# Kernel tuning notes

Measured on AMD Instinct MI355X. Metric: run time of the kernel, lower is better.

Reference implementation:

```python
"""Hybrid decoder trunk (Hymba-style parallel head groups) with two causal token mixers.

Each layer is a single mixer sub-layer with DeepNorm post-normalisation and adaLN conditioning:
    shift, scale, gate = split(SiLU(c) @ W_ada + b_ada)
    h   = x * (1 + scale) + shift                           # modulated (already normalised) stream
    P   = h @ W_in  -> [uA | vA | zA | q | k | vB | zB]     # single combined input projection
    yA  = chunked gMLP spatial gating unit (8 groups, 128-position causal chunks)
    yB  = stick-breaking attention (8 heads, strictly causal, 128-query blocks)
    y   = concat(SiLU(zA) * yA, SiLU(zB) * yB) @ W_out       # single output projection
    x   = LayerNorm(alpha * x + gate * y),  alpha = (2*DEPTH)^(1/4)
Inputs: x (BATCH, SEQ, D_MODEL) f32, c (BATCH, D_MODEL) f32, per-layer weights stacked on a DEPTH axis.
Output: (BATCH, SEQ, D_MODEL).
"""
import math
import jax, jax.numpy as jnp
from jax import lax
import numpy as np

D_MODEL = 1024
BATCH = 8
SEQ = 2048
DEPTH = 1

D_MIX = D_MODEL
D_A = D_MIX // 2
D_B = D_MIX - D_A
N_GROUPS_A = 8
GROUP_DIM_A = D_A // N_GROUPS_A
HEAD_DIM = 64
N_HEADS_B = D_B // HEAD_DIM
CHUNK = 128
Q_BLOCK = 128
D_IN_PROJ = 3 * D_A + 4 * D_B
LN_EPS = 1e-5
DEEPNORM_ALPHA = (2.0 * DEPTH) ** 0.25
DEEPNORM_BETA = (8.0 * DEPTH) ** -0.25


def layer_norm(x, g, b):
    xf = x.astype(jnp.float32)
    mu = jnp.mean(xf, axis=-1, keepdims=True)
    var = jnp.mean(jnp.square(xf - mu), axis=-1, keepdims=True)
    y = (xf - mu) * lax.rsqrt(var + LN_EPS) * g.astype(jnp.float32) + b.astype(jnp.float32)
    return y.astype(x.dtype)


def chunked_sgu(u, v, ln_g, ln_b, w_s, b_s):
    """gMLP spatial gating within causal chunks of CHUNK positions.
    u, v: (B, S, D_A) after GELU; w_s: (G, CHUNK, CHUNK); b_s: (G, CHUNK)."""
    bsz, seq, _ = u.shape
    n_chunks = seq // CHUNK
    v = layer_norm(v, ln_g, ln_b)
    v = v.reshape(bsz, n_chunks, CHUNK, N_GROUPS_A, GROUP_DIM_A)
    causal = jnp.tril(jnp.ones((CHUNK, CHUNK), dtype=bool))
    w = jnp.where(causal[None], w_s, 0.0).astype(v.dtype)
    mixed = jnp.einsum('gts,bnsgc->bntgc', w, v) + b_s.T[None, None, :, :, None]
    return u * mixed.reshape(bsz, seq, D_A)


def stick_breaking_attention(q, k, v):
    """Strictly causal stick-breaking attention.
    q, k, v: (B, H, S, Dh). A[t,s] = sigmoid(z_ts) * prod_{s<j<t} (1 - sigmoid(z_tj))."""
    bsz, n_heads, seq, dh = q.shape
    n_blocks = seq // Q_BLOCK
    scale = 1.0 / math.sqrt(dh)
    q_blocks = q.reshape(bsz, n_heads, n_blocks, Q_BLOCK, dh).transpose(2, 0, 1, 3, 4)
    s_pos = jnp.arange(seq)

    def one_block(args):
        qb, blk = args
        z = jnp.einsum('bhtd,bhsd->bhts', qb, k).astype(jnp.float32) * scale
        t_pos = blk * Q_BLOCK + jnp.arange(Q_BLOCK)
        causal = s_pos[None, :] < t_pos[:, None]
        log_beta = jax.nn.log_sigmoid(z)
        log_1m_beta = jnp.where(causal, -jax.nn.softplus(z), 0.0)
        log_stick = lax.cumsum(log_1m_beta, axis=3, reverse=True) - log_1m_beta
        a = jnp.where(causal, jnp.exp(log_beta + log_stick), 0.0).astype(v.dtype)
        return jnp.einsum('bhts,bhsd->bhtd', a, v)

    out = lax.map(one_block, (q_blocks, jnp.arange(n_blocks)))
    return out.transpose(1, 0, 3, 2, 4).reshape(bsz, seq, n_heads * dh)


def setup_inputs(seed: int = 0) -> dict:
    key = jax.random.key(seed)
    ks = jax.random.split(key, 12)
    f32 = jnp.float32
    x = jax.random.normal(ks[0], (BATCH, SEQ, D_MODEL), f32)
    c = jax.random.normal(ks[1], (BATCH, D_MODEL), f32)
    w_ada = jax.random.normal(ks[2], (DEPTH, D_MODEL, 3 * D_MODEL), f32) * (0.5 * D_MODEL ** -0.5)
    b_ada = jax.random.normal(ks[3], (DEPTH, 3 * D_MODEL), f32) * 0.02
    w_in = jax.random.normal(ks[4], (DEPTH, D_MODEL, D_IN_PROJ), f32) * D_MODEL ** -0.5
    sgu_ln_g = 1.0 + 0.05 * jax.random.normal(ks[5], (DEPTH, D_A), f32)
    sgu_ln_b = 0.02 * jax.random.normal(ks[6], (DEPTH, D_A), f32)
    w_spatial = jax.random.normal(ks[7], (DEPTH, N_GROUPS_A, CHUNK, CHUNK), f32) * CHUNK ** -0.5
    b_spatial = 1.0 + 0.1 * jax.random.normal(ks[8], (DEPTH, N_GROUPS_A, CHUNK), f32)
    w_out = jax.random.normal(ks[9], (DEPTH, D_MIX, D_MODEL), f32) * (DEEPNORM_BETA * D_MIX ** -0.5)
    ln_g = 1.0 + 0.05 * jax.random.normal(ks[10], (DEPTH, D_MODEL), f32)
    ln_b = 0.02 * jax.random.normal(ks[11], (DEPTH, D_MODEL), f32)
    return {"x": x, "c": c, "w_ada": w_ada, "b_ada": b_ada, "w_in": w_in,
            "sgu_ln_g": sgu_ln_g, "sgu_ln_b": sgu_ln_b, "w_spatial": w_spatial,
            "b_spatial": b_spatial, "w_out": w_out, "ln_g": ln_g, "ln_b": ln_b}


def reference(x, c, w_ada, b_ada, w_in, sgu_ln_g, sgu_ln_b, w_spatial, b_spatial, w_out, ln_g, ln_b):
    bsz, seq, _ = x.shape
    split_points = np.cumsum([D_A, D_A, D_A, D_B, D_B, D_B])
    silu_c = jax.nn.silu(c)
    for layer in range(DEPTH):
        mod = silu_c @ w_ada[layer] + b_ada[layer]
        shift, scale, gate = jnp.split(mod, 3, axis=-1)
        h = x * (1.0 + scale[:, None, :]) + shift[:, None, :]

        proj = h @ w_in[layer]
        u_a, v_a, z_a, q, k, v_b, z_b = jnp.split(proj, split_points, axis=-1)

        y_a = chunked_sgu(jax.nn.gelu(u_a), jax.nn.gelu(v_a), sgu_ln_g[layer], sgu_ln_b[layer],
                          w_spatial[layer], b_spatial[layer])

        def heads(t):
            return t.reshape(bsz, seq, N_HEADS_B, HEAD_DIM).transpose(0, 2, 1, 3)
        y_b = stick_breaking_attention(heads(q), heads(k), heads(v_b))

        y = jnp.concatenate([jax.nn.silu(z_a) * y_a, jax.nn.silu(z_b) * y_b], axis=-1)
        y = y @ w_out[layer]

        x = layer_norm(DEEPNORM_ALPHA * x + gate[:, None, :] * y, ln_g[layer], ln_b[layer])
    return x
```

## Files before the change

### kernel.hip

```cpp
#include <hip/hip_runtime.h>
#include <hip/hip_cooperative_groups.h>
#include <cstdint>
#include <cstdio>
namespace cg = cooperative_groups;

#ifndef MODE
#define MODE 0
#endif

typedef unsigned short bf16_t;
typedef short bf16x8 __attribute__((ext_vector_type(8)));
typedef _Float16 f16x8 __attribute__((ext_vector_type(8)));
typedef float f32x4 __attribute__((ext_vector_type(4)));
typedef float f32x16 __attribute__((ext_vector_type(16)));
typedef unsigned u32x2 __attribute__((ext_vector_type(2)));
typedef unsigned u32x4 __attribute__((ext_vector_type(4)));

constexpr int D_MODEL = 1024, BATCH = 8, SEQ = 2048, NTOK = BATCH * SEQ;
constexpr int NPROJ = 3584, CHUNK = 128, NGRP = 8, NHEAD = 8;
constexpr int C_U = 0, C_V = 512, C_ZA = 1024, C_Q = 1536, C_K = 2048, C_VB = 2560, C_ZB = 3072;
constexpr float LN_EPS = 1e-5f;
constexpr float ALPHA = 1.189207115002721f;
constexpr float LOG2E = 1.4426950408889634f;
constexpr float QSCALE = 0.125f * LOG2E;
// ... 130 lines not shown
    float* tb = (float*)(lds + 49152);
    {   const int n4 = tid & 15, kk = tid >> 4;
        f32x4 v0, v1; int tile = blockIdx.x;
        auto tile_src = [&](int tl, const float*& W, bf16_t*& Wt, int& N, int& k0, int& n0) {
            if (tl < 896) { W = p.w_in; Wt = (bf16_t*)(p.ws + OFF_WIN); N = NPROJ; k0 = (tl / 56) * 64; n0 = (tl % 56) * 64; }
            else { const int t2 = tl - 896; W = p.w_out; Wt = (bf16_t*)(p.ws + OFF_WOUT); N = D_MODEL; k0 = (t2 / 16) * 64; n0 = (t2 % 16) * 64; } };
        if (tile < 896 + 256) { const float* W; bf16_t* Wt; int N, k0, n0; tile_src(tile, W, Wt, N, k0, n0);
            v0 = __builtin_nontemporal_load((const f32x4*)(W + (size_t)(k0 + kk) * N + n0 + n4 * 4)); v1 = __builtin_nontemporal_load((const f32x4*)(W + (size_t)(k0 + kk + 32) * N + n0 + n4 * 4)); }
        for (; tile < 896 + 256; tile += gridDim.x) {
            const float* W; bf16_t* Wt; int N, k0, n0; tile_src(tile, W, Wt, N, k0, n0);
            tb[kk * 65 + n4 * 4 + 0] = v0[0]; tb[kk * 65 + n4 * 4 + 1] = v0[1]; tb[kk * 65 + n4 * 4 + 2] = v0[2]; tb[kk * 65 + n4 * 4 + 3] = v0[3];
            tb[(kk + 32) * 65 + n4 * 4 + 0] = v1[0]; tb[(kk + 32) * 65 + n4 * 4 + 1] = v1[1]; tb[(kk + 32) * 65 + n4 * 4 + 2] = v1[2]; tb[(kk + 32) * 65 + n4 * 4 + 3] = v1[3];
            __syncthreads();
            const int nt2 = tile + gridDim.x;
            if (nt2 < 896 + 256) { const float* W2; bf16_t* Wt2; int N2, k02, n02; tile_src(nt2, W2, Wt2, N2, k02, n02);
                v0 = __builtin_nontemporal_load((const f32x4*)(W2 + (size_t)(k02 + kk) * N2 + n02 + n4 * 4)); v1 = __builtin_nontemporal_load((const f32x4*)(W2 + (size_t)(k02 + kk + 32) * N2 + n02 + n4 * 4)); }
            { const int n = tid >> 3, ks = tid & 7; u32x4 o;
              o[0] = cvt_pk_bf16(tb[(ks * 8 + 0) * 65 + n], tb[(ks * 8 + 1) * 65 + n]); o[1] = cvt_pk_bf16(tb[(ks * 8 + 2) * 65 + n], tb[(ks * 8 + 3) * 65 + n]);
              o[2] = cvt_pk_bf16(tb[(ks * 8 + 4) * 65 + n], tb[(ks * 8 + 5) * 65 + n]); o[3] = cvt_pk_bf16(tb[(ks * 8 + 6) * 65 + n], tb[(ks * 8 + 7) * 65 + n]);
              *(u32x4*)(Wt + (size_t)(n0 + n) * D_MODEL + k0 + ks * 8) = o; }
            __syncthreads();
        }
    }
    bf16_t* wsp = (bf16_t*)(p.ws + OFF_WSP);
    for (int i = blockIdx.x * NT + tid; i < NGRP * CHUNK * CHUNK / 8; i += gridDim.x * NT) {
        const int e = i * 8, t = (e >> 7) & 127, s0 = e & 127;
        const f32x4 a = *(const f32x4*)(p.w_sp + e), b = *(const f32x4*)(p.w_sp + e + 4);
        float v[8] = {a[0], a[1], a[2], a[3], b[0], b[1], b[2], b[3]};
#pragma unroll
        for (int j = 0; j < 8; ++j) v[j] = (s0 + j <= t) ? v[j] : 0.f;
        u32x4 o; o[0] = cvt_pk_bf16(v[0], v[1]); o[1] = cvt_pk_bf16(v[2], v[3]); o[2] = cvt_pk_bf16(v[4], v[5]); o[3] = cvt_pk_bf16(v[6], v[7]);
        *(u32x4*)(wsp + e) = o;
    }
}

__device__ void p_hconv(const Params& p) {
    const float* mod = (const float*)(p.ws + OFF_MOD); bf16_t* hb = (bf16_t*)(p.ws + OFF_HB);
    int tid = threadIdx.x; asm volatile("" : "+v"(tid));
    const size_t stride = (size_t)gridDim.x * NT, total = (size_t)NTOK * D_MODEL / 8;
    for (size_t i0 = (size_t)blockIdx.x * NT + tid; i0 < total; i0 += 4 * stride) {
        f32x4 x0[4], x1[4];
#pragma unroll
        for (int u = 0; u < 4; ++u) { const size_t i = i0 + u * stride; if (i < total) { x0[u] = __builtin_nontemporal_load((const f32x4*)(p.x + i * 8)); x1[u] = __builtin_nontemporal_load((const f32x4*)(p.x + i * 8 + 4)); } }
#pragma unroll
        for (int u = 0; u < 4; ++u) { const size_t i = i0 + u * stride; if (i < total) {
            const size_t e = i * 8; const int col = (int)(e & 1023); const int b = (int)(e >> 21);
            const f32x4 sh0 = *(const f32x4*)(mod + b * 3072 + col), sh1 = *(const f32x4*)(mod + b * 3072 + col + 4);
            const f32x4 sc0 = *(const f32x4*)(mod + b * 3072 + 1024 + col), sc1 = *(const f32x4*)(mod + b * 3072 + 1024 + col + 4);
            const f32x4 h0 = x0[u] * (1.0f + sc0) + sh0, h1 = x1[u] * (1.0f + sc1) + sh1;
            u32x4 o; o[0] = cvt_pk_bf16(h0[0], h0[1]); o[1] = cvt_pk_bf16(h0[2], h0[3]); o[2] = cvt_pk_bf16(h1[0], h1[1]); o[3] = cvt_pk_bf16(h1[2], h1[3]);
            *(u32x4*)(hb + e) = o; } }
    }
}

constexpr int BM = 256, BK = 64, HALF = 128, NXCD = 8, WGM = 8, HT = HALF * BK;
__device__ __forceinline__ int lds_byte(int r, int c) { int st = (r >> 4) * 2 + (c >> 5), rr = r & 15, cc = c & 31, ob = rr * 64 + cc * 2; return st * 1024 + (ob ^ (((ob >> 9) & 1) << 5)); }
__device__ __forceinline__ void stage_rc(int b, int& R, int& C) { int st = b / 1024, sb = b % 1024, swz = sb ^ (((sb >> 9) & 1) << 5); R = (st >> 1) * 16 + swz / 64; C = (st & 1) * 32 + (swz % 64) / 2; }

struct TileOrder {
    int nM, nN, nwg, G, c;
    __device__ void init(int M, int N, int G_, int c_) { nM = M / BM; nN = N / BM; nwg = nM * nN; G = G_; c = c_; }
    __device__ bool next(int i, int& pm, int& pn) const { const long L = (long)i * G + c; if (L >= nwg) return false; map((int)L, pm, pn); return true; }
    __device__ void map(int L, int& pm, int& pn) const {
        int wgid = L; { const int q = nwg / NXCD, r = nwg % NXCD, xcd = wgid % NXCD, off = wgid / NXCD; wgid = (xcd < r ? xcd * (q + 1) : r * (q + 1) + (xcd - r) * q) + off; }
        const int nig = WGM * nN, gid = wgid / nig, fm = gid * WGM, gsz = (nM - fm) < WGM ? (nM - fm) : WGM;
        pm = fm + ((wgid % nig) % gsz); pn = (wgid % nig) / gsz;
    }
};

__device__ __forceinline__ void gemm_tile(const bf16_t* __restrict__ A, const bf16_t* __restrict__ Bt, const int K, const int brow, const int bcol, bf16_t* shm, f32x4 (&acc)[2][2][4][2], const bool half = false) {
#define SA(b, h) (shm + ((b) * 2 + (h)) * HT)
#define SB(b, h) (shm + (4 + (b) * 2 + (h)) * HT)
#define STAGE(P, BASE, br, kt) do { const char* _gb = (const char*)(BASE) + ((size_t)(br) * K + (size_t)(kt) * BK) * 2; \
    for (int _i = 0; _i < 2; ++_i) { int _b = gtx * 16 + _i * 8192; \
      __builtin_amdgcn_global_load_lds((const unsigned*)(_gb + soff[_i]), (__attribute__((address_space(3))) unsigned*)((char*)(P) + _b), 16, 0, 0); } } while (0)
#define LDA(dst, b, h) for (int m = 0; m < 4; ++m) for (int k = 0; k < 2; ++k) \
    dst[m][k] = *reinterpret_cast<const bf16x8*>((char*)SA(b, h) + lds_byte(wr * 64 + m * 16 + fr, k * 32 + fq * 8))
#define LDB(dst, b, h) for (int n = 0; n < 2; ++n) for (int k = 0; k < 2; ++k) \
    dst[n][k] = *reinterpret_cast<const bf16x8*>((char*)SB(b, h) + lds_byte(wc * 32 + n * 16 + fr, k * 32 + fq * 8))
#define MMA(ai, bj, At_, Bt_) do { __builtin_amdgcn_s_setprio(1); \
    for (int m = 0; m < 4; ++m) for (int n = 0; n < 2; ++n) for (int k = 0; k < 2; ++k) \
      acc[ai][bj][m][n] = __builtin_amdgcn_mfma_f32_16x16x32_bf16(Bt_[n][k], At_[m][k], acc[ai][bj][m][n], 0, 0, 0); \
    __builtin_amdgcn_s_setprio(0); } while (0)
#define WAIT_V(n) asm volatile("s_waitcnt vmcnt(" #n ")" ::: "memory")
#define WAIT_L(n) asm volatile("s_waitcnt lgkmcnt(" #n ")" ::: "memory")
#define BAR __builtin_amdgcn_s_barrier()
#define SCHED __builtin_amdgcn_sched_barrier(0)
    int gtx = threadIdx.x; asm volatile("" : "+v"(gtx));
    const int wid = gtx >> 6, lane = gtx & 63, wr = __builtin_amdgcn_readfirstlane(wid >> 2), wc = wid & 3, fr = lane & 15, fq = lane >> 4;
#pragma unroll
    for (int a = 0; a < 2; ++a)
#pragma unroll
        for (int b = 0; b < 2; ++b)
#pragma unroll
            for (int m = 0; m < 4; ++m)
#pragma unroll
                for (int n = 0; n < 2; ++n) acc[a][b][m][n] = (f32x4){0.f, 0.f, 0.f, 0.f};
    bf16x8 At[4][2], B0[2][2], B1[2][2];
    unsigned soff[2];
    for (int _i = 0; _i < 2; ++_i) { int _r, _c; stage_rc(gtx * 16 + _i * 8192, _r, _c); soff[_i] = (unsigned)(_r * K + _c) * 2u; }
    const int nt = K / BK;
    STAGE(SB(0, 0), Bt, bcol, 0); STAGE(SA(0, 0), A, brow, 0);
    STAGE(SB(0, 1), Bt, bcol + HALF, 0); STAGE(SA(0, 1), A, brow + HALF, 0);
    if (wr == 1) BAR;
    WAIT_V(4); BAR;
    STAGE(SB(1, 0), Bt, bcol, 1); STAGE(SA(1, 0), A, brow, 1); STAGE(SB(1, 1), Bt, bcol + HALF, 1);
    WAIT_V(6); BAR;
    for (int t = 0; t < nt - 2; t += 2) {
        LDB(B0, 0, 0); SCHED; LDA(At, 0, 0); STAGE(SA(1, 1), A, brow + HALF, t + 1);
        WAIT_L(8); BAR; WAIT_L(0); MMA(0, 0, At, B0); BAR; SCHED;
        LDB(B1, 0, 1); STAGE(SB(0, 0), Bt, bcol, t + 2);
        BAR; WAIT_L(0); MMA(0, 1, At, B1); BAR;
        if (!half) { LDA(At, 0, 1); } STAGE(SA(0, 0), A, brow, t + 2);
        BAR; WAIT_L(0); if (!half) { MMA(1, 0, At, B0); } BAR; SCHED;
        STAGE(SB(0, 1), Bt, bcol + HALF, t + 2);
        WAIT_V(6); BAR; if (!half) { MMA(1, 1, At, B1); } BAR;
        LDB(B0, 1, 0); SCHED; LDA(At, 1, 0); STAGE(SA(0, 1), A, brow + HALF, t + 2);
        WAIT_L(8); BAR; WAIT_L(0); MMA(0, 0, At, B0); BAR; SCHED;
        LDB(B1, 1, 1); STAGE(SB(1, 0), Bt, bcol, t + 3);
        BAR; WAIT_L(0); MMA(0, 1, At, B1); BAR;
        if (!half) { LDA(At, 1, 1); } STAGE(SA(1, 0), A, brow, t + 3);
        BAR; WAIT_L(0); if (!half) { MMA(1, 0, At, B0); } BAR; SCHED;
        STAGE(SB(1, 1), Bt, bcol + HALF, t + 3);
        WAIT_V(6); BAR; if (!half) { MMA(1, 1, At, B1); } BAR;
    }
    { LDB(B0, 0, 0); LDA(At, 0, 0); STAGE(SA(1, 1), A, brow + HALF, nt - 1);
      BAR; WAIT_L(0); MMA(0, 0, At, B0); BAR;
      LDB(B1, 0, 1); BAR; WAIT_L(0); MMA(0, 1, At, B1); BAR;
      if (!half) { LDA(At, 0, 1); } WAIT_V(4); BAR; WAIT_L(0); if (!half) { MMA(1, 0, At, B0); MMA(1, 1, At, B1); } BAR; }
    { LDB(B0, 1, 0); LDA(At, 1, 0); WAIT_V(2); BAR; WAIT_L(0); MMA(0, 0, At, B0); BAR;
      LDB(B1, 1, 1); WAIT_V(0); BAR; WAIT_L(0); MMA(0, 1, At, B1); BAR;
      if (!half) { LDA(At, 1, 1); } BAR; WAIT_L(0); if (!half) { MMA(1, 0, At, B0); MMA(1, 1, At, B1); } BAR; }
    if (wr == 0) BAR;
#undef SA
#undef SB
#undef STAGE
#undef LDA
#undef LDB
#undef MMA
}

__device__ void p_inproj(const Params& p, unsigned char* lds) {
    const bf16_t* hb = (const bf16_t*)(p.ws + OFF_HB); const bf16_t* winT = (const bf16_t*)(p.ws + OFF_WIN); bf16_t* proj = (bf16_t*)(p.ws + OFF_PROJ);
    TileOrder ord; ord.init(NTOK, NPROJ, gridDim.x, blockIdx.x);
    const int G = gridDim.x, rem = ord.nwg % G, nsplit = (rem > 0 && 2 * rem <= G) ? rem : 0, nfull = ord.nwg - nsplit, nunits = nfull + 2 * nsplit;
    for (int i = 0;; ++i) {
        const int u = i * G + (int)blockIdx.x; if (u >= nunits) break;
        int pm, pn; const bool half = (u >= nfull); const int hsel = half ? ((u - nfull) & 1) : 0;
        ord.map(half ? nfull + ((u - nfull) >> 1) : u, pm, pn);
        f32x4 acc[2][2][4][2];
        gemm_tile(hb, winT, D_MODEL, pm * BM + hsel * HALF, pn * BM, (bf16_t*)lds, acc, half);
        int tx = threadIdx.x; asm volatile("" : "+v"(tx));
        const int wid = tx >> 6, lane = tx & 63, wr = wid >> 2, wc = wid & 3, fr = lane & 15, fq = lane >> 4;
        const int seg = pn >> 1;
#pragma unroll
        for (int ai = 0; ai < 2; ++ai) {
            if (half && ai == 1) break;
#pragma unroll
            for (int m = 0; m < 4; ++m) {
                const int row = pm * BM + hsel * HALF + ai * HALF + wr * 64 + m * 16 + fr;
                bf16_t* rowp = proj + (size_t)row * NPROJ + pn * BM + wc * 32 + fq * 4;
#pragma unroll
                for (int bj = 0; bj < 2; ++bj)
#pragma unroll
                    for (int n = 0; n < 2; ++n) {
                        f32x4 v = acc[ai][bj][m][n];
                        if (seg <= 1) { v[0] = geluf_(v[0]); v[1] = geluf_(v[1]); v[2] = geluf_(v[2]); v[3] = geluf_(v[3]); }
                        else if (seg == 2 || seg == 6) { v[0] = siluf_(v[0]); v[1] = siluf_(v[1]); v[2] = siluf_(v[2]); v[3] = siluf_(v[3]); }
                        else if (seg == 3) { v = v * QSCALE; }
                        u32x2 o; o[0] = cvt_pk_bf16(v[0], v[1]); o[1] = cvt_pk_bf16(v[2], v[3]);
                        *(u32x2*)(rowp + bj * HALF + n * 16) = o;
                    }
            }
        }
        asm volatile("s_waitcnt vmcnt(0)" ::: "memory");
    }
}

constexpr size_t OFF_STATS = 256 * 1024;
__device__ void p_outproj(const Params& p, unsigned char* lds, const XcdBarrier& bar, const bool fused) {
    const bf16_t* yb = (const bf16_t*)(p.ws + OFF_Y); const bf16_t* woutT = (const bf16_t*)(p.ws + OFF_WOUT); const float* mod = (const float*)(p.ws + OFF_MOD);
    TileOrder ord; ord.init(NTOK, D_MODEL, gridDim.x, blockIdx.x);
    for (int i = 0;; ++i) {
        int pm, pn; if (!ord.next(i, pm, pn)) break;
        f32x4 acc[2][2][4][2];
        gemm_tile(yb, woutT, D_MODEL, pm * BM, pn * BM, (bf16_t*)lds, acc);
        int tx = threadIdx.x; asm volatile("" : "+v"(tx));
        const int wid = tx >> 6, lane = tx & 63, wr = wid >> 2, wc = wid & 3, fr = lane & 15, fq = lane >> 4;
        const int b = (pm * BM) / SEQ; const int col0 = pn * BM + wc * 32 + fq * 4;
        {   f32x4 gate[2][2];
#pragma unroll
            for (int bj = 0; bj < 2; ++bj)
#pragma unroll
                for (int n = 0; n < 2; ++n) gate[bj][n] = *(const f32x4*)(mod + b * 3072 + 2048 + col0 + bj * HALF + n * 16);
#pragma unroll
            for (int ai = 0; ai < 2; ++ai) {
                f32x4 xv[4][2][2];
#pragma unroll
                for (int m = 0; m < 4; ++m) { const size_t off = (size_t)(pm * BM + ai * HALF + wr * 64 + m * 16 + fr) * D_MODEL + col0;
#pragma unroll
                    for (int bj = 0; bj < 2; ++bj)
#pragma unroll
                        for (int n = 0; n < 2; ++n) xv[m][bj][n] = __builtin_nontemporal_load((const f32x4*)(p.x + off + bj * HALF + n * 16)); }
#pragma unroll
                for (int m = 0; m < 4; ++m)
#pragma unroll
                    for (int bj = 0; bj < 2; ++bj)
#pragma unroll
                        for (int n = 0; n < 2; ++n) acc[ai][bj][m][n] = xv[m][bj][n] * ALPHA + gate[bj][n] * acc[ai][bj][m][n];
            } }
        if (!fused) {
#pragma unroll
            for (int ai = 0; ai < 2; ++ai)
#pragma unroll
                for (int m = 0; m < 4; ++m) { const size_t off = (size_t)(pm * BM + ai * HALF + wr * 64 + m * 16 + fr) * D_MODEL + col0;
#pragma unroll
                    for (int bj = 0; bj < 2; ++bj)
#pragma unroll
                        for (int n = 0; n < 2; ++n) *(f32x4*)(p.out + off + bj * HALF + n * 16) = acc[ai][bj][m][n]; }
            asm volatile("s_waitcnt vmcnt(0)" ::: "memory");
            continue;
        }
        float* P = (float*)lds;
        float* S = (float*)(lds + 8192);
        float* gstats = (float*)(p.ws + OFF_STATS);
#pragma unroll
        for (int ai = 0; ai < 2; ++ai)
#pragma unroll
            for (int m = 0; m < 4; ++m) { float s1 = 0.f, s2 = 0.f;
#pragma unroll
                for (int bj = 0; bj < 2; ++bj)
#pragma unroll
                    for (int n = 0; n < 2; ++n) { const f32x4 v = acc[ai][bj][m][n]; s1 += (v[0] + v[1]) + (v[2] + v[3]); s2 += (v[0] * v[0] + v[1] * v[1]) + (v[2] * v[2] + v[3] * v[3]); }
                s1 += __shfl_xor(s1, 16); s2 += __shfl_xor(s2, 16); s1 += __shfl_xor(s1, 32); s2 += __shfl_xor(s2, 32);
                if (fq == 0) { const int rl = ai * HALF + wr * 64 + m * 16 + fr; P[(rl * 4 + wc) * 2] = s1; P[(rl * 4 + wc) * 2 + 1] = s2; } }
        __syncthreads();
        if (tx < 256) { const f32x4 a = *(const f32x4*)(P + tx * 8), c2 = *(const f32x4*)(P + tx * 8 + 4);
            float* gp = gstats + ((size_t)(pm * BM + tx) * 4 + pn) * 2; gp[0] = (a[0] + a[2]) + (c2[0] + c2[2]); gp[1] = (a[1] + a[3]) + (c2[1] + c2[3]); }
        xcd_barrier(bar);
        if (tx < 256) { const float* gp = gstats + (size_t)(pm * BM + tx) * 8; const f32x4 a = *(const f32x4*)gp, c2 = *(const f32x4*)(gp + 4);
            const float mean = ((a[0] + a[2]) + (c2[0] + c2[2])) * (1.0f / 1024.f); const float ex2 = ((a[1] + a[3]) + (c2[1] + c2[3])) * (1.0f / 1024.f);
            const float var = fmaxf(ex2 - mean * mean, 0.f); S[tx * 2] = mean; S[tx * 2 + 1] = 1.0f / sqrtf(var + LN_EPS); }
        __syncthreads();
        {   f32x4 gg[2][2], bb[2][2];
#pragma unroll
            for (int bj = 0; bj < 2; ++bj)
#pragma unroll
                for (int n = 0; n < 2; ++n) { gg[bj][n] = *(const f32x4*)(p.ln_g + col0 + bj * HALF + n * 16); bb[bj][n] = *(const f32x4*)(p.ln_b + col0 + bj * HALF + n * 16); }
#pragma unroll
            for (int ai = 0; ai < 2; ++ai)
#pragma unroll
                for (int m = 0; m < 4; ++m) { const int rl = ai * HALF + wr * 64 + m * 16 + fr; const float mean = S[rl * 2], rstd = S[rl * 2 + 1];
                    const size_t off = (size_t)(pm * BM + rl) * D_MODEL + col0;
#pragma unroll
                    for (int bj = 0; bj < 2; ++bj)
#pragma unroll
                        for (int n = 0; n < 2; ++n) __builtin_nontemporal_store((acc[ai][bj][m][n] - mean) * rstd * gg[bj][n] + bb[bj][n], (f32x4*)(p.out + off + bj * HALF + n * 16)); } }
    }
}

constexpr int KROW = 72;
__device__ __forceinline__ float relu_(float x) { int i = __builtin_bit_cast(int, x); i = i > 0 ? i : 0; return __builtin_bit_cast(float, i); }
__device__ __forceinline__ void softplus_pack(const f32x16& z, f16x8 (&lf)[2]) {
    unsigned w[8];
#pragma unroll
    for (int i = 0; i < 8; ++i) {
        const float z0 = z[2 * i], z1 = z[2 * i + 1];
        const float l0 = __builtin_amdgcn_logf(1.0f + __builtin_amdgcn_exp2f(-__builtin_fabsf(z0))), l1 = __builtin_amdgcn_logf(1.0f + __builtin_amdgcn_exp2f(-__builtin_fabsf(z1)));
        w[i] = cvt_pk_f16(relu_(z0) + l0, relu_(z1) + l1);
    }
    u32x4 t0 = {w[0], w[1], w[2], w[3]}, t1 = {w[4], w[5], w[6], w[7]};
    lf[0] = __builtin_bit_cast(f16x8, t0); lf[1] = __builtin_bit_cast(f16x8, t1);
}
__device__ __forceinline__ void expo_pack(const f32x16& z, const f32x16& cum, bf16x8 (&pf)[2]) {
    unsigned w[8];
#pragma unroll
    for (int i = 0; i < 8; ++i) w[i] = cvt_pk_bf16(__builtin_amdgcn_exp2f(z[2 * i] + cum[2 * i]), __builtin_amdgcn_exp2f(z[2 * i + 1] + cum[2 * i + 1]));
    u32x4 t0 = {w[0], w[1], w[2], w[3]}, t1 = {w[4], w[5], w[6], w[7]};
    pf[0] = __builtin_bit_cast(bf16x8, t0); pf[1] = __builtin_bit_cast(bf16x8, t1);
}
__device__ __forceinline__ void exp_pack(const f32x16& e, bf16x8 (&pf)[2]) {
    unsigned w[8];
#pragma unroll
    for (int i = 0; i < 8; ++i) w[i] = cvt_pk_bf16(__builtin_amdgcn_exp2f(e[2 * i]), __builtin_amdgcn_exp2f(e[2 * i + 1]));
    u32x4 t0 = {w[0], w[1], w[2], w[3]}, t1 = {w[4], w[5], w[6], w[7]};
    pf[0] = __builtin_bit_cast(bf16x8, t0); pf[1] = __builtin_bit_cast(bf16x8, t1);
}
__device__ __forceinline__ f32x16 bcast16(float v) { f32x16 r;
#pragma unroll
    for (int i = 0; i < 16; ++i) r[i] = v;
    return r; }

__device__ __forceinline__ void tile_transpose(float* reg, const f32x16& acc, const float add, const int c, const int hh, const int lane, f32x4 (&out)[4]) {
    asm volatile("" ::: "memory");
#pragma unroll
    for (int g4 = 0; g4 < 4; ++g4) { f32x4 v = {acc[4 * g4 + 0] + add, acc[4 * g4 + 1] + add, acc[4 * g4 + 2] + add, acc[4 * g4 + 3] + add}; *(f32x4*)(reg + c * 36 + 8 * g4 + 4 * hh) = v; }
    asm volatile("" ::: "memory");
    const int t = lane >> 1, half = lane & 1;
#pragma unroll
    for (int j = 0; j < 4; ++j) out[j] = *(const f32x4*)(reg + t * 36 + half * 16 + 4 * j);
    asm volatile("" ::: "memory");
}

__device__ __forceinline__ void attn_unit(const Params& p, unsigned char* lds, const int b, const int h, const int qb) {
    const bf16_t* proj = (const bf16_t*)(p.ws + OFF_PROJ); bf16_t* yb = (bf16_t*)(p.ws + OFF_Y);
    int tid = threadIdx.x; asm volatile("" : "+v"(tid)); const int lane = tid & 63, wave = __builtin_amdgcn_readfirstlane(tid >> 6), c = lane & 31, hh = lane >> 5;
    bf16_t* Ks = (bf16_t*)lds;
    bf16_t* Vt = (bf16_t*)(lds + 2 * 64 * KROW * 2);
    const size_t tokbase = (size_t)b * SEQ; const int q0 = qb * 256, tq0 = q0 + wave * 32;
    bf16x8 qf[4];
    { const bf16_t* qp = proj + (tokbase + tq0 + c) * NPROJ + C_Q + h * 64 + hh * 8;
#pragma unroll
      for (int ks = 0; ks < 4; ++ks) qf[ks] = *(const bf16x8*)(qp + ks * 16);
#pragma unroll
      for (int ks = 0; ks < 4; ++ks) asm volatile("" : "+v"(qf[ks])); }
    f16x8 uf[2], nones;
#pragma unroll
    for (int ks2 = 0; ks2 < 2; ++ks2)
#pragma unroll
        for (int jj = 0; jj < 8; ++jj) { const int key = 16 * ks2 + 8 * (jj >> 2) + 4 * hh + (jj & 3); uf[ks2][jj] = (key >= c) ? (_Float16)-1.0f : (_Float16)0.0f; }
#pragma unroll
    for (int jj = 0; jj < 8; ++jj) nones[jj] = (_Float16)-1.0f;
    f32x16 o0 = bcast16(0.f), o1 = bcast16(0.f);
    float R = 0.f;
    const int ntile = (q0 + 256) / 64;
    const int skey = tid >> 3, sch = tid & 7; const int spk = (skey & ~12) | ((skey & 4) << 1) | ((skey & 8) >> 1);
    u32x4 kreg, vreg;
    { const bf16_t* kp = proj + (tokbase + (ntile - 1) * 64 + skey) * NPROJ + h * 64 + sch * 8; kreg = *(const u32x4*)(kp + C_K); vreg = *(const u32x4*)(kp + C_VB); }
    volatile int* flags = (volatile int*)(lds + 73728);
    bool wdone = false;
    int buf = 0;
    { *(u32x4*)(Ks + (buf * 64 + skey) * KROW + sch * 8) = kreg;
      bf16_t* vp = Vt + (buf * 64 + sch * 8) * KROW + spk;
#pragma unroll
      for (int e = 0; e < 4; ++e) { vp[(2 * e) * KROW] = (bf16_t)(vreg[e] & 0xffffu); vp[(2 * e + 1) * KROW] = (bf16_t)(vreg[e] >> 16); } }
    __syncthreads();
    for (int kt = ntile - 1; kt >= 0; --kt) {
        if (kt > 0) { const bf16_t* kp = proj + (tokbase + (kt - 1) * 64 + skey) * NPROJ + h * 64 + sch * 8; kreg = *(const u32x4*)(kp + C_K); vreg = *(const u32x4*)(kp + C_VB); }
        const bf16_t* Kb = Ks + buf * 64 * KROW; const bf16_t* Vb = Vt + buf * 64 * KROW;
        if (wdone) {
        } else if (kt * 64 + 64 <= tq0) {
            f32x16 z1 = bcast16(0.f), z0 = bcast16(0.f);
#pragma unroll
            for (int ks = 0; ks < 4; ++ks) { const bf16x8 kf = *(const bf16x8*)(Kb + (32 + c) * KROW + ks * 16 + hh * 8); z1 = __builtin_amdgcn_mfma_f32_32x32x16_bf16(kf, qf[ks], z1, 0, 0, 0); }
#pragma unroll
            for (int ks = 0; ks < 4; ++ks) { const bf16x8 kf = *(const bf16x8*)(Kb + (c) * KROW + ks * 16 + hh * 8); z0 = __builtin_amdgcn_mfma_f32_32x32x16_bf16(kf, qf[ks], z0, 0, 0, 0); }
            f16x8 lf1[2], lf0[2];
            softplus_pack(z1, lf1);
            f32x16 e1 = z1 + R, e0 = z0 + R;
            e1 = __builtin_amdgcn_mfma_f32_32x32x16_f16(uf[0], lf1[0], e1, 0, 0, 0);
            e1 = __builtin_amdgcn_mfma_f32_32x32x16_f16(uf[1], lf1[1], e1, 0, 0, 0);
            e0 = __builtin_amdgcn_mfma_f32_32x32x16_f16(nones, lf1[0], e0, 0, 0, 0);
            e0 = __builtin_amdgcn_mfma_f32_32x32x16_f16(nones, lf1[1], e0, 0, 0, 0);
            softplus_pack(z0, lf0);
            e0 = __builtin_amdgcn_mfma_f32_32x32x16_f16(uf[0], lf0[0], e0, 0, 0, 0);
            e0 = __builtin_amdgcn_mfma_f32_32x32x16_f16(uf[1], lf0[1], e0, 0, 0, 0);
            bf16x8 pf1[2], pf0[2];
            exp_pack(e1, pf1);
#pragma unroll
            for (int ks2 = 0; ks2 < 2; ++ks2) {
                const bf16x8 v0 = *(const bf16x8*)(Vb + (c) * KROW + 32 + ks2 * 16 + hh * 8), v1 = *(const bf16x8*)(Vb + (32 + c) * KROW + 32 + ks2 * 16 + hh * 8);
                o0 = __builtin_amdgcn_mfma_f32_32x32x16_bf16(v0, pf1[ks2], o0, 0, 0, 0); o1 = __builtin_amdgcn_mfma_f32_32x32x16_bf16(v1, pf1[ks2], o1, 0, 0, 0);
            }
            exp_pack(e0, pf0);
            R = __shfl(e0[0] - z0[0], c);
#pragma unroll
            for (int ks2 = 0; ks2 < 2; ++ks2) {
                const bf16x8 v0 = *(const bf16x8*)(Vb + (c) * KROW + ks2 * 16 + hh * 8), v1 = *(const bf16x8*)(Vb + (32 + c) * KROW + ks2 * 16 + hh * 8);
                o0 = __builtin_amdgcn_mfma_f32_32x32x16_bf16(v0, pf0[ks2], o0, 0, 0, 0); o1 = __builtin_amdgcn_mfma_f32_32x32x16_bf16(v1, pf0[ks2], o1, 0, 0, 0);
            }
        } else {
#pragma unroll 1
            for (int sub = 1; sub >= 0; --sub) {
                const int ks0 = kt * 64 + sub * 32;
                if (ks0 <= tq0) {
                    f32x16 z = bcast16(0.f);
#pragma unroll
                    for (int ks = 0; ks < 4; ++ks) { const bf16x8 kf = *(const bf16x8*)(Kb + (sub * 32 + c) * KROW + ks * 16 + hh * 8); z = __builtin_amdgcn_mfma_f32_32x32x16_bf16(kf, qf[ks], z, 0, 0, 0); }
                    if (ks0 == tq0) {
#pragma unroll
                        for (int r = 0; r < 16; ++r) { const int s = (r & 3) + 8 * (r >> 2) + 4 * hh; z[r] = (s >= c) ? -__builtin_inff() : z[r]; }
                    }
                    f16x8 lf[2]; softplus_pack(z, lf);
                    f32x16 cum = bcast16(R);
                    cum = __builtin_amdgcn_mfma_f32_32x32x16_f16(uf[0], lf[0], cum, 0, 0, 0);
                    cum = __builtin_amdgcn_mfma_f32_32x32x16_f16(uf[1], lf[1], cum, 0, 0, 0);
                    bf16x8 pf[2]; expo_pack(z, cum, pf);
                    R = __shfl(cum[0], c);
#pragma unroll
                    for (int ks2 = 0; ks2 < 2; ++ks2) {
                        const bf16x8 v0 = *(const bf16x8*)(Vb + (c) * KROW + sub * 32 + ks2 * 16 + hh * 8), v1 = *(const bf16x8*)(Vb + (32 + c) * KROW + sub * 32 + ks2 * 16 + hh * 8);
                        o0 = __builtin_amdgcn_mfma_f32_32x32x16_bf16(v0, pf[ks2], o0, 0, 0, 0); o1 = __builtin_amdgcn_mfma_f32_32x32x16_bf16(v1, pf[ks2], o1, 0, 0, 0);
                    }
                }
            }
        }
        wdone = (__builtin_amdgcn_ballot_w64(R > -160.0f) == 0ull);
        if (lane == 0) flags[(kt & 1) * 8 + wave] = wdone ? 1 : 0;
        if (kt > 0) {
            const int nb = buf ^ 1;
            *(u32x4*)(Ks + (nb * 64 + skey) * KROW + sch * 8) = kreg;
            bf16_t* vp = Vt + (nb * 64 + sch * 8) * KROW + spk;
#pragma unroll
            for (int e = 0; e < 4; ++e) { vp[(2 * e) * KROW] = (bf16_t)(vreg[e] & 0xffffu); vp[(2 * e + 1) * KROW] = (bf16_t)(vreg[e] >> 16); }
        }
        __syncthreads();
        buf ^= 1;
        { int alld = 1;
#pragma unroll
          for (int w = 0; w < 8; ++w) alld &= flags[(kt & 1) * 8 + w];
          if (__builtin_amdgcn_readfirstlane(alld)) break; }
    }
    { float* reg = (float*)(lds + 36864 + wave * 4608);
      const int t = lane >> 1, half = lane & 1; const size_t tok = tokbase + tq0 + t;
      const bf16_t* zp = proj + tok * NPROJ + C_ZB + h * 64 + half * 16; bf16_t* yp = yb + tok * D_MODEL + 512 + h * 64 + half * 16;
      u32x4 zz[2][2];
#pragma unroll
      for (int dt = 0; dt < 2; ++dt) { zz[dt][0] = *(const u32x4*)(zp + dt * 32); zz[dt][1] = *(const u32x4*)(zp + dt * 32 + 8); }
#pragma unroll
      for (int dt = 0; dt < 2; ++dt) { f32x4 ov[4]; tile_transpose(reg, dt ? o1 : o0, 0.f, c, hh, lane, ov);
#pragma unroll
          for (int q = 0; q < 2; ++q) { const u32x4 z4 = zz[dt][q]; const f32x4 a = ov[2 * q], b2 = ov[2 * q + 1]; u32x4 o;
              o[0] = cvt_pk_bf16(bflo(z4[0]) * a[0], bfhi(z4[0]) * a[1]); o[1] = cvt_pk_bf16(bflo(z4[1]) * a[2], bfhi(z4[1]) * a[3]);
              o[2] = cvt_pk_bf16(bflo(z4[2]) * b2[0], bfhi(z4[2]) * b2[1]); o[3] = cvt_pk_bf16(bflo(z4[3]) * b2[2], bfhi(z4[3]) * b2[3]);
              *(u32x4*)(yp + dt * 32 + 8 * q) = o; } } }
}

constexpr int VROW = 136;
__device__ __forceinline__ void sgu_item(const Params& p, unsigned char* lds, const int ch, const int hf) {
    const bf16_t* proj = (const bf16_t*)(p.ws + OFF_PROJ); bf16_t* yb = (bf16_t*)(p.ws + OFF_Y); const bf16_t* wsp = (const bf16_t*)(p.ws + OFF_WSP);
    int tid = threadIdx.x; asm volatile("" : "+v"(tid)); const int lane = tid & 63, wave = __builtin_amdgcn_readfirstlane(tid >> 6), c = lane & 31, hh = lane >> 5;
    float* stats = (float*)(lds + 73728);
    bf16_t* vw = (bf16_t*)(lds + wave * 8704);
    const size_t tok0 = (size_t)ch * CHUNK;
    const int g = hf * 4 + (wave >> 1), ct = wave & 1, ch0 = g * 64 + ct * 32;
    u32x4 vv[2][4];
#pragma unroll
    for (int i = 0; i < 2; ++i) { const bf16_t* vp = proj + (tok0 + lane + 64 * i) * NPROJ + C_V + ch0;
#pragma unroll
        for (int j = 0; j < 4; ++j) vv[i][j] = *(const u32x4*)(vp + 8 * j); }
    bf16x8 wf[20];
#pragma unroll
    for (int tt = 0; tt < 4; ++tt) { const bf16_t* wrow = wsp + ((size_t)g * CHUNK + tt * 32 + c) * CHUNK + hh * 8;
#pragma unroll
        for (int ks = 0; ks < 2 * (tt + 1); ++ks) wf[tt * (tt + 1) + ks] = *(const bf16x8*)(wrow + ks * 16); }
    { const int l16 = lane & 15, tq = lane >> 4;
#pragma unroll
      for (int it4 = 0; it4 < 4; ++it4) { const int token = wave * 16 + it4 * 4 + tq; const bf16_t* vp = proj + (tok0 + token) * NPROJ + C_V + l16 * 8; float s1 = 0.f, s2 = 0.f;
          u32x4 w[4];
#pragma unroll
          for (int i = 0; i < 4; ++i) w[i] = *(const u32x4*)(vp + i * 128);
#pragma unroll
          for (int i = 0; i < 4; ++i)
#pragma unroll
              for (int e = 0; e < 4; ++e) { const float a = bflo(w[i][e]), bb = bfhi(w[i][e]); s1 += a + bb; s2 += a * a + bb * bb; }
#pragma unroll
          for (int o = 1; o < 16; o <<= 1) { s1 += __shfl_xor(s1, o); s2 += __shfl_xor(s2, o); }
          const float mean = s1 * (1.0f / 512.f); const float var = fmaxf(s2 * (1.0f / 512.f) - mean * mean, 0.f);
          if (l16 == 0) { stats[token * 2] = mean; stats[token * 2 + 1] = 1.0f / sqrtf(var + LN_EPS); } } }
    __syncthreads();
#pragma unroll
    for (int i = 0; i < 2; ++i) { const int sidx = lane + 64 * i; const float mean = stats[sidx * 2], rstd = stats[sidx * 2 + 1];
#pragma unroll
        for (int j = 0; j < 4; ++j)
#pragma unroll
            for (int e = 0; e < 4; ++e) { const int cl = 8 * j + 2 * e; const unsigned w = vv[i][j][e];
                const float a = (bflo(w) - mean) * rstd * p.sgu_g[ch0 + cl] + p.sgu_b[ch0 + cl], bb = (bfhi(w) - mean) * rstd * p.sgu_g[ch0 + cl + 1] + p.sgu_b[ch0 + cl + 1];
                vw[cl * VROW + sidx] = f2bf(a); vw[(cl + 1) * VROW + sidx] = f2bf(bb); } }
    asm volatile("" ::: "memory");
    const bf16_t* vrow = vw + c * VROW + hh * 8;
    float* reg = (float*)(lds + 74752 + wave * 4608);
#pragma unroll
    for (int tt = 0; tt < 4; ++tt) {
        const float bs = p.b_sp[g * CHUNK + tt * 32 + c];
        const int t2 = lane >> 1, half = lane & 1; const size_t tok = tok0 + tt * 32 + t2;
        const bf16_t* up = proj + tok * NPROJ + C_U + ch0 + half * 16; const bf16_t* zp = proj + tok * NPROJ + C_ZA + ch0 + half * 16; bf16_t* yp = yb + tok * D_MODEL + ch0 + half * 16;
        const u32x4 u0 = *(const u32x4*)(up), u1 = *(const u32x4*)(up + 8), z0 = *(const u32x4*)(zp), z1 = *(const u32x4*)(zp + 8);
        f32x16 acc = bcast16(0.f);
#pragma unroll
        for (int ks = 0; ks < 2 * (tt + 1); ++ks) { const bf16x8 af = *(const bf16x8*)(vrow + ks * 16); acc = __builtin_amdgcn_mfma_f32_32x32x16_bf16(af, wf[tt * (tt + 1) + ks], acc, 0, 0, 0); }
        f32x4 mv[4]; tile_transpose(reg, acc, bs, c, hh, lane, mv);
#pragma unroll
        for (int q = 0; q < 2; ++q) { const u32x4 uu = q ? u1 : u0, zz = q ? z1 : z0; const f32x4 a = mv[2 * q], b2 = mv[2 * q + 1]; u32x4 o;
            o[0] = cvt_pk_bf16(bflo(zz[0]) * bflo(uu[0]) * a[0], bfhi(zz[0]) * bfhi(uu[0]) * a[1]); o[1] = cvt_pk_bf16(bflo(zz[1]) * bflo(uu[1]) * a[2], bfhi(zz[1]) * bfhi(uu[1]) * a[3]);
            o[2] = cvt_pk_bf16(bflo(zz[2]) * bflo(uu[2]) * b2[0], bfhi(zz[2]) * bfhi(uu[2]) * b2[1]); o[3] = cvt_pk_bf16(bflo(zz[3]) * bflo(uu[3]) * b2[2], bfhi(zz[3]) * bfhi(uu[3]) * b2[3]);
            *(u32x4*)(yp + 8 * q) = o; }
    }
    __syncthreads();
}

__device__ void p_mixers(const Params& p, unsigned char* lds) {
    for (int it = blockIdx.x; it < 256; it += gridDim.x) {
        const int xcd = it & 7, slot = it >> 3; const int bh = xcd * 8 + (slot >> 2), pr = slot & 3;
        for (int u = 0; u < 2; ++u) attn_unit(p, lds, bh >> 3, bh & 7, u ? pr : 7 - pr);
    }
    for (int it = blockIdx.x; it < 256; it += gridDim.x) sgu_item(p, lds, it >> 1, it & 1);
}

__device__ void p_ln(const Params& p) {
    int tid = threadIdx.x; asm volatile("" : "+v"(tid)); const int lane = tid & 63, wave = tid >> 6;
    for (int row = blockIdx.x * 8 + wave; row < NTOK; row += gridDim.x * 8) {
        float* rp = p.out + (size_t)row * D_MODEL; f32x4 v[4]; float s = 0.f;
#pragma unroll
        for (int j = 0; j < 4; ++j) { v[j] = *(const f32x4*)(rp + lane * 4 + 256 * j); s += (v[j][0] + v[j][1]) + (v[j][2] + v[j][3]); }
#pragma unroll
        for (int o = 32; o; o >>= 1) s += __shfl_xor(s, o);
        const float mu = s * (1.0f / 1024.f); float q = 0.f;
#pragma unroll
        for (int j = 0; j < 4; ++j) { const f32x4 d = v[j] - mu; q += (d[0] * d[0] + d[1] * d[1]) + (d[2] * d[2] + d[3] * d[3]); }
#pragma unroll
        for (int o = 32; o; o >>= 1) q += __shfl_xor(q, o);
        const float rstd = 1.0f / sqrtf(q * (1.0f / 1024.f) + LN_EPS);
#pragma unroll
        for (int j = 0; j < 4; ++j) { const int col = lane * 4 + 256 * j; const f32x4 g = *(const f32x4*)(p.ln_g + col), bb = *(const f32x4*)(p.ln_b + col);
            *(f32x4*)(rp + col) = (v[j] - mu) * rstd * g + bb; }
    }
}

#if MODE == 0
__global__ void __launch_bounds__(NT, 2) mega(Params p) {
    extern __shared__ __attribute__((aligned(16))) unsigned char lds[];
    volatile LAS unsigned* st = (volatile LAS unsigned*)((LAS unsigned char*)lds + 131072);
    if (threadIdx.x == 0) { st[0] = 0u; st[1] = 0u; st[2] = 0u; st[3] = 0u; }
    __syncthreads();
    const XcdBarrier bar = xcd_barrier_post((unsigned*)(p.ws + OFF_BAR), st);
    p0_prologue(p, lds); xcd_barrier(bar);
    p_hconv(p); xcd_barrier(bar);
    p_inproj(p, lds); xcd_barrier(bar);
    p_mixers(p, lds); xcd_barrier(bar);
    const bool fused = (gridDim.x == 256);
    p_outproj(p, lds, bar, fused);
    if (!fused) { cg::this_grid().sync(); p_ln(p); }
}
#else
__global__ void __launch_bounds__(NT, 2) mega(Params p) { extern __shared__ __attribute__((aligned(16))) unsigned char lds[]; p0_prologue(p, lds); }
__global__ void __launch_bounds__(NT, 2) k_ph1(Params p) { p_hconv(p); }
__global__ void __launch_bounds__(NT, 2) k_ph2(Params p) { extern __shared__ __attribute__((aligned(16))) unsigned char lds[]; p_inproj(p, lds); }
__global__ void __launch_bounds__(NT, 2) k_ph3(Params p) { extern __shared__ __attribute__((aligned(16))) unsigned char lds[]; p_mixers(p, lds); }
__global__ void __launch_bounds__(NT, 2) k_ph4(Params p) { extern __shared__ __attribute__((aligned(16))) unsigned char lds[]; XcdBarrier bar{}; p_outproj(p, lds, bar, false); }
__global__ void __launch_bounds__(NT, 2) k_ph5(Params p) { p_ln(p); }
#endif

extern "C" void kernel_launch(void* const* d_in, const int* in_sizes, int n_in, void* d_out, int out_size, void* d_ws, size_t ws_size, hipStream_t stream) {
    static int grid_blocks = 0;
    if (!grid_blocks) {
        int dev = 0, cus = 0, per_cu = 0;
        (void)hipGetDevice(&dev);
        (void)hipDeviceGetAttribute(&cus, hipDeviceAttributeMultiprocessorCount, dev);
        if (hipFuncSetAttribute((const void*)mega, hipFuncAttributeMaxDynamicSharedMemorySize, LDS_BYTES) != hipSuccess) fprintf(stderr, "hipFuncSetAttribute failed\n");
        if (hipOccupancyMaxActiveBlocksPerMultiprocessor(&per_cu, (const void*)mega, NT, LDS_BYTES) != hipSuccess || per_cu < 1) { fprintf(stderr, "occupancy query: %d\n", per_cu); per_cu = 1; }
        (void)hipGetLastError();
        if (per_cu > 1) per_cu = 1;
        grid_blocks = cus * per_cu;
    }
    Params p{};
    p.x = (const float*)d_in[0]; p.c = (const float*)d_in[1]; p.w_ada = (const float*)d_in[2]; p.b_ada = (const float*)d_in[3]; p.w_in = (const float*)d_in[4];
    p.sgu_g = (const float*)d_in[5]; p.sgu_b = (const float*)d_in[6]; p.w_sp = (const float*)d_in[7]; p.b_sp = (const float*)d_in[8]; p.w_out = (const float*)d_in[9];
    p.ln_g = (const float*)d_in[10]; p.ln_b = (const float*)d_in[11]; p.out = (float*)d_out; p.ws = (unsigned char*)d_ws; p.phase = 0; p.pad = 0;
#if MODE == 0
    (void)hipMemsetAsync((char*)d_ws + OFF_BAR, 0, XCD_BAR_WORDS * 4, stream);
    void* args[] = {&p};
    hipError_t e = hipLaunchCooperativeKernel((const void*)mega, dim3(grid_blocks), dim3(NT), args, LDS_BYTES, stream);
    if (e != hipSuccess) fprintf(stderr, "cooperative launch failed: %s (grid %d)\n", hipGetErrorString(e), grid_blocks);
#else
    hipFuncSetAttribute((const void*)k_ph2, hipFuncAttributeMaxDynamicSharedMemorySize, LDS_BYTES);
    hipFuncSetAttribute((const void*)k_ph3, hipFuncAttributeMaxDynamicSharedMemorySize, LDS_BYTES);
    hipFuncSetAttribute((const void*)k_ph4, hipFuncAttributeMaxDynamicSharedMemorySize, LDS_BYTES);
    hipLaunchKernelGGL(mega, dim3(grid_blocks), dim3(NT), LDS_BYTES, stream, p);
    hipLaunchKernelGGL(k_ph1, dim3(grid_blocks), dim3(NT), 0, stream, p);
    hipLaunchKernelGGL(k_ph2, dim3(grid_blocks), dim3(NT), LDS_BYTES, stream, p);
    hipLaunchKernelGGL(k_ph3, dim3(grid_blocks), dim3(NT), LDS_BYTES, stream, p);
    hipLaunchKernelGGL(k_ph4, dim3(grid_blocks), dim3(NT), LDS_BYTES, stream, p);
    hipLaunchKernelGGL(k_ph5, dim3(grid_blocks), dim3(NT), 0, stream, p);
#endif
}
```

Before: 343.3 us.

## Make stick-breaking attention wave-independent with per-wave K/V staging in LDS

```diff
diff --git a/kernel.hip b/kernel.hip
--- a/kernel.hip
+++ b/kernel.hip
@@ -456,116 +456,66 @@
     asm volatile("" ::: "memory");
 }
 
-__device__ __forceinline__ void attn_unit(const Params& p, unsigned char* lds, const int b, const int h, const int qb) {
+constexpr int VTROW = 40;
+__device__ __forceinline__ void attn_wave_item(const Params& p, unsigned char* lds, const int b, const int h, const int qblk) {
     const bf16_t* proj = (const bf16_t*)(p.ws + OFF_PROJ); bf16_t* yb = (bf16_t*)(p.ws + OFF_Y);
     int tid = threadIdx.x; asm volatile("" : "+v"(tid)); const int lane = tid & 63, wave = __builtin_amdgcn_readfirstlane(tid >> 6), c = lane & 31, hh = lane >> 5;
-    bf16_t* Ks = (bf16_t*)lds;
-    bf16_t* Vt = (bf16_t*)(lds + 2 * 64 * KROW * 2);
-    const size_t tokbase = (size_t)b * SEQ; const int q0 = qb * 256, tq0 = q0 + wave * 32;
+    bf16_t* Kw = (bf16_t*)(lds + wave * 9728);
+    bf16_t* Vt = (bf16_t*)(lds + wave * 9728 + 4608);
+    const size_t tokbase = (size_t)b * SEQ; const int tq0 = qblk * 32;
     bf16x8 qf[4];
     { const bf16_t* qp = proj + (tokbase + tq0 + c) * NPROJ + C_Q + h * 64 + hh * 8;
 #pragma unroll
-      for (int ks = 0; ks < 4; ++ks) qf[ks] = *(const bf16x8*)(qp + ks * 16);
-#pragma unroll
-      for (int ks = 0; ks < 4; ++ks) asm volatile("" : "+v"(qf[ks])); }
-    f16x8 uf[2], nones;
+      for (int ks = 0; ks < 4; ++ks) qf[ks] = *(const bf16x8*)(qp + ks * 16); }
+    f16x8 uf[2];
 #pragma unroll
     for (int ks2 = 0; ks2 < 2; ++ks2)
 #pragma unroll
         for (int jj = 0; jj < 8; ++jj) { const int key = 16 * ks2 + 8 * (jj >> 2) + 4 * hh + (jj & 3); uf[ks2][jj] = (key >= c) ? (_Float16)-1.0f : (_Float16)0.0f; }
-#pragma unroll
-    for (int jj = 0; jj < 8; ++jj) nones[jj] = (_Float16)-1.0f;
     f32x16 o0 = bcast16(0.f), o1 = bcast16(0.f);
     float R = 0.f;
-    const int ntile = (q0 + 256) / 64;
-    const int skey = tid >> 3, sch = tid & 7; const int spk = (skey & ~12) | ((skey & 4) << 1) | ((skey & 8) >> 1);
-    u32x4 kreg, vreg;
-    { const bf16_t* kp = proj + (tokbase + (ntile - 1) * 64 + skey) * NPROJ + h * 64 + sch * 8; kreg = *(const u32x4*)(kp + C_K); vreg = *(const u32x4*)(kp + C_VB); }
-    volatile int* flags = (volatile int*)(lds + 73728);
-    bool wdone = false;
-    int buf = 0;
-    { *(u32x4*)(Ks + (buf * 64 + skey) * KROW + sch * 8) = kreg;
-      bf16_t* vp = Vt + (buf * 64 + sch * 8) * KROW + spk;
-#pragma unroll
-      for (int e = 0; e < 4; ++e) { vp[(2 * e) * KROW] = (bf16_t)(vreg[e] & 0xffffu); vp[(2 * e + 1) * KROW] = (bf16_t)(vreg[e] >> 16); } }
-    __syncthreads();
-    for (int kt = ntile - 1; kt >= 0; --kt) {
-        if (kt > 0) { const bf16_t* kp = proj + (tokbase + (kt - 1) * 64 + skey) * NPROJ + h * 64 + sch * 8; kreg = *(const u32x4*)(kp + C_K); vreg = *(const u32x4*)(kp + C_VB); }
-        const bf16_t* Kb = Ks + buf * 64 * KROW; const bf16_t* Vb = Vt + buf * 64 * KROW;
-        if (wdone) {
-        } else if (kt * 64 + 64 <= tq0) {
-            f32x16 z1 = bcast16(0.f), z0 = bcast16(0.f);
-#pragma unroll
-            for (int ks = 0; ks < 4; ++ks) { const bf16x8 kf = *(const bf16x8*)(Kb + (32 + c) * KROW + ks * 16 + hh * 8); z1 = __builtin_amdgcn_mfma_f32_32x32x16_bf16(kf, qf[ks], z1, 0, 0, 0); }
-#pragma unroll
-            for (int ks = 0; ks < 4; ++ks) { const bf16x8 kf = *(const bf16x8*)(Kb + (c) * KROW + ks * 16 + hh * 8); z0 = __builtin_amdgcn_mfma_f32_32x32x16_bf16(kf, qf[ks], z0, 0, 0, 0); }
-            f16x8 lf1[2], lf0[2];
-            softplus_pack(z1, lf1);
-            f32x16 e1 = z1 + R, e0 = z0 + R;
-            e1 = __builtin_amdgcn_mfma_f32_32x32x16_f16(uf[0], lf1[0], e1, 0, 0, 0);
-            e1 = __builtin_amdgcn_mfma_f32_32x32x16_f16(uf[1], lf1[1], e1, 0, 0, 0);
-            e0 = __builtin_amdgcn_mfma_f32_32x32x16_f16(nones, lf1[0], e0, 0, 0, 0);
-            e0 = __builtin_amdgcn_mfma_f32_32x32x16_f16(nones, lf1[1], e0, 0, 0, 0);
-            softplus_pack(z0, lf0);
-            e0 = __builtin_amdgcn_mfma_f32_32x32x16_f16(uf[0], lf0[0], e0, 0, 0, 0);
-            e0 = __builtin_amdgcn_mfma_f32_32x32x16_f16(uf[1], lf0[1], e0, 0, 0, 0);
-            bf16x8 pf1[2], pf0[2];
-            exp_pack(e1, pf1);
-#pragma unroll
-            for (int ks2 = 0; ks2 < 2; ++ks2) {
-                const bf16x8 v0 = *(const bf16x8*)(Vb + (c) * KROW + 32 + ks2 * 16 + hh * 8), v1 = *(const bf16x8*)(Vb + (32 + c) * KROW + 32 + ks2 * 16 + hh * 8);
-                o0 = __builtin_amdgcn_mfma_f32_32x32x16_bf16(v0, pf1[ks2], o0, 0, 0, 0); o1 = __builtin_amdgcn_mfma_f32_32x32x16_bf16(v1, pf1[ks2], o1, 0, 0, 0);
-            }
-            exp_pack(e0, pf0);
-            R = __shfl(e0[0] - z0[0], c);
-#pragma unroll
-            for (int ks2 = 0; ks2 < 2; ++ks2) {
-                const bf16x8 v0 = *(const bf16x8*)(Vb + (c) * KROW + ks2 * 16 + hh * 8), v1 = *(const bf16x8*)(Vb + (32 + c) * KROW + ks2 * 16 + hh * 8);
-                o0 = __builtin_amdgcn_mfma_f32_32x32x16_bf16(v0, pf0[ks2], o0, 0, 0, 0); o1 = __builtin_amdgcn_mfma_f32_32x32x16_bf16(v1, pf0[ks2], o1, 0, 0, 0);
-            }
-        } else {
-#pragma unroll 1
-            for (int sub = 1; sub >= 0; --sub) {
-                const int ks0 = kt * 64 + sub * 32;
-                if (ks0 <= tq0) {
-                    f32x16 z = bcast16(0.f);
-#pragma unroll
-                    for (int ks = 0; ks < 4; ++ks) { const bf16x8 kf = *(const bf16x8*)(Kb + (sub * 32 + c) * KROW + ks * 16 + hh * 8); z = __builtin_amdgcn_mfma_f32_32x32x16_bf16(kf, qf[ks], z, 0, 0, 0); }
-                    if (ks0 == tq0) {
-#pragma unroll
-                        for (int r = 0; r < 16; ++r) { const int s = (r & 3) + 8 * (r >> 2) + 4 * hh; z[r] = (s >= c) ? -__builtin_inff() : z[r]; }
-                    }
-                    f16x8 lf[2]; softplus_pack(z, lf);
-                    f32x16 cum = bcast16(R);
-                    cum = __builtin_amdgcn_mfma_f32_32x32x16_f16(uf[0], lf[0], cum, 0, 0, 0);
-                    cum = __builtin_amdgcn_mfma_f32_32x32x16_f16(uf[1], lf[1], cum, 0, 0, 0);
-                    bf16x8 pf[2]; expo_pack(z, cum, pf);
-                    R = __shfl(cum[0], c);
-#pragma unroll
-                    for (int ks2 = 0; ks2 < 2; ++ks2) {
-                        const bf16x8 v0 = *(const bf16x8*)(Vb + (c) * KROW + sub * 32 + ks2 * 16 + hh * 8), v1 = *(const bf16x8*)(Vb + (32 + c) * KROW + sub * 32 + ks2 * 16 + hh * 8);
-                        o0 = __builtin_amdgcn_mfma_f32_32x32x16_bf16(v0, pf[ks2], o0, 0, 0, 0); o1 = __builtin_amdgcn_mfma_f32_32x32x16_bf16(v1, pf[ks2], o1, 0, 0, 0);
-                    }
-                }
-            }
-        }
-        wdone = (__builtin_amdgcn_ballot_w64(R > -160.0f) == 0ull);
-        if (lane == 0) flags[(kt & 1) * 8 + wave] = wdone ? 1 : 0;
-        if (kt > 0) {
-            const int nb = buf ^ 1;
-            *(u32x4*)(Ks + (nb * 64 + skey) * KROW + sch * 8) = kreg;
-            bf16_t* vp = Vt + (nb * 64 + sch * 8) * KROW + spk;
-#pragma unroll
-            for (int e = 0; e < 4; ++e) { vp[(2 * e) * KROW] = (bf16_t)(vreg[e] & 0xffffu); vp[(2 * e + 1) * KROW] = (bf16_t)(vreg[e] >> 16); }
-        }
-        __syncthreads();
-        buf ^= 1;
-        { int alld = 1;
-#pragma unroll
-          for (int w = 0; w < 8; ++w) alld &= flags[(kt & 1) * 8 + w];
-          if (__builtin_amdgcn_readfirstlane(alld)) break; }
-    }
-    { float* reg = (float*)(lds + 36864 + wave * 4608);
+    const int swr = ((c >> 3) & 3) << 3;
+    const int lkey = lane >> 3, lch = lane & 7;
+    const bf16_t* kvbase = proj + (tokbase + lkey) * NPROJ + h * 64 + lch * 8;
+    u32x4 kreg[4], vreg[4];
+#pragma unroll
+    for (int j = 0; j < 4; ++j) { const bf16_t* rp = kvbase + (size_t)(tq0 + 8 * j) * NPROJ; kreg[j] = *(const u32x4*)(rp + C_K); vreg[j] = *(const u32x4*)(rp + C_VB); }
+#pragma unroll
+    for (int ks = 0; ks < 4; ++ks) asm volatile("" : "+v"(qf[ks]));
+    for (int ks0 = tq0; ks0 >= 0; ks0 -= 32) {
+        asm volatile("" ::: "memory");
+#pragma unroll
+        for (int j = 0; j < 4; ++j) { const int key = lkey + 8 * j; const int spk = ((key & ~12) | ((key & 4) << 1) | ((key & 8) >> 1)) ^ ((lch & 3) << 3);
+            *(u32x4*)(Kw + key * KROW + lch * 8) = kreg[j];
+            bf16_t* vp = Vt + (lch * 8) * VTROW + spk;
+#pragma unroll
+            for (int e = 0; e < 4; ++e) { vp[(2 * e) * VTROW] = (bf16_t)(vreg[j][e] & 0xffffu); vp[(2 * e + 1) * VTROW] = (bf16_t)(vreg[j][e] >> 16); } }
+        asm volatile("" ::: "memory");
+        if (ks0 >= 32) {
+#pragma unroll
+            for (int j = 0; j < 4; ++j) { const bf16_t* rp = kvbase + (size_t)(ks0 - 32 + 8 * j) * NPROJ; kreg[j] = *(const u32x4*)(rp + C_K); vreg[j] = *(const u32x4*)(rp + C_VB); }
+        }
+        f32x16 z = bcast16(0.f);
+#pragma unroll
+        for (int ks = 0; ks < 4; ++ks) { const bf16x8 kf = *(const bf16x8*)(Kw + c * KROW + ks * 16 + hh * 8); z = __builtin_amdgcn_mfma_f32_32x32x16_bf16(kf, qf[ks], z, 0, 0, 0); }
+        if (ks0 == tq0) {
+#pragma unroll
+            for (int r = 0; r < 16; ++r) { const int sl = (r & 3) + 8 * (r >> 2) + 4 * hh; z[r] = (sl >= c) ? -__builtin_inff() : z[r]; }
+        }
+        f16x8 lf[2]; softplus_pack(z, lf);
+        f32x16 e = z + R;
+        e = __builtin_amdgcn_mfma_f32_32x32x16_f16(uf[0], lf[0], e, 0, 0, 0);
+        e = __builtin_amdgcn_mfma_f32_32x32x16_f16(uf[1], lf[1], e, 0, 0, 0);
+        bf16x8 pf[2]; exp_pack(e, pf);
+        { const float z0 = z[0]; const float cum0 = (z0 == -__builtin_inff()) ? R : (e[0] - z0); R = __shfl(cum0, c); }
+#pragma unroll
+        for (int ks2 = 0; ks2 < 2; ++ks2) {
+            const bf16x8 v0 = *(const bf16x8*)(Vt + (c) * VTROW + ((ks2 * 16 + hh * 8) ^ swr)), v1 = *(const bf16x8*)(Vt + (32 + c) * VTROW + ((ks2 * 16 + hh * 8) ^ swr));
+            o0 = __builtin_amdgcn_mfma_f32_32x32x16_bf16(v0, pf[ks2], o0, 0, 0, 0); o1 = __builtin_amdgcn_mfma_f32_32x32x16_bf16(v1, pf[ks2], o1, 0, 0, 0);
+        }
+        if (__builtin_amdgcn_ballot_w64(R > -140.0f) == 0ull) break;
+    }
+    { float* reg = (float*)(lds + 77824 + wave * 4608);
       const int t = lane >> 1, half = lane & 1; const size_t tok = tokbase + tq0 + t;
       const bf16_t* zp = proj + tok * NPROJ + C_ZB + h * 64 + half * 16; bf16_t* yp = yb + tok * D_MODEL + 512 + h * 64 + half * 16;
       u32x4 zz[2][2];
@@ -644,10 +594,12 @@
 }
 
 __device__ void p_mixers(const Params& p, unsigned char* lds) {
+    const int wave = __builtin_amdgcn_readfirstlane((int)threadIdx.x >> 6);
     for (int it = blockIdx.x; it < 256; it += gridDim.x) {
         const int xcd = it & 7, slot = it >> 3; const int bh = xcd * 8 + (slot >> 2), pr = slot & 3;
-        for (int u = 0; u < 2; ++u) attn_unit(p, lds, bh >> 3, bh & 7, u ? pr : 7 - pr);
-    }
+        for (int u = 0; u < 2; ++u) attn_wave_item(p, lds, bh >> 3, bh & 7, (u ? pr : 7 - pr) * 8 + wave);
+    }
+    __syncthreads();
     for (int it = blockIdx.x; it < 256; it += gridDim.x) sgu_item(p, lds, it >> 1, it & 1);
 }
 
```

Measured after the change: 328.2 us. 4.4% less time.
